# Performance work log

Hardware: AMD Instinct MI355X
Metric: run time of the kernel (lower is better)

Reference implementation:

```python
import jax
import jax.numpy as jnp
from jax import lax

D_MODEL = 1024
BATCH = 4
SEQ = 4096
DEPTH = 4
DEC_BATCH = 128
DEC_SEQ = 4

MIX_WIDTH = D_MODEL
HEAD_DIM = 64
ATTN_WIDTH = D_MODEL // 2
N_HEADS = ATTN_WIDTH // HEAD_DIM
N_KV_HEADS = 2
GQA_GROUP = N_HEADS // N_KV_HEADS
KV_WIDTH = N_KV_HEADS * HEAD_DIM
WINDOW = 128
BLOCK_Q = 128
RWKV_WIDTH = D_MODEL // 4
RWKV_HEAD = 64
RWKV_HEADS = RWKV_WIDTH // RWKV_HEAD
LORA_W = 64
LORA_A = 64
LORA_G = 128
RWKV_PROJ = 3 * RWKV_WIDTH + LORA_W + LORA_A + LORA_G
LRU_WIDTH = D_MODEL // 4
LRU_BLOCKS = 4
LRU_BLOCK = LRU_WIDTH // LRU_BLOCKS
CONV_W = 4
LRU_C = 8.0
IN_COLS = ATTN_WIDTH + 2 * KV_WIDTH + RWKV_PROJ + 2 * LRU_WIDTH
IN_SPLITS = (ATTN_WIDTH, ATTN_WIDTH + KV_WIDTH, ATTN_WIDTH + 2 * KV_WIDTH,
             ATTN_WIDTH + 2 * KV_WIDTH + RWKV_PROJ, ATTN_WIDTH + 2 * KV_WIDTH + RWKV_PROJ + LRU_WIDTH)
RWKV_SPLITS = (RWKV_WIDTH, 2 * RWKV_WIDTH, 3 * RWKV_WIDTH, 3 * RWKV_WIDTH + LORA_W,
               3 * RWKV_WIDTH + LORA_W + LORA_A)
D_FF = -(-(8 * D_MODEL) // (3 * 256)) * 256
PLE_DIM = 256
RMS_EPS = 1e-6
GN_EPS = 64e-5


def rmsnorm(x, g):
    xf = x.astype(jnp.float32)
    y = xf * lax.rsqrt(jnp.mean(xf * xf, -1, keepdims=True) + RMS_EPS)
    return (y * g.astype(jnp.float32)).astype(x.dtype)


def _sink_probs(s, sink, mask):
    s = jnp.where(mask, s, -jnp.inf)
    m = jnp.maximum(jnp.max(s, -1, keepdims=True), sink)
    e = jnp.exp(s - m)
    return e / (jnp.sum(e, -1, keepdims=True) + jnp.exp(sink - m))


def swa_prompt(q, k, v, sinks):
    b, t = q.shape[:2]
    nb = t // BLOCK_Q
    qb = q.reshape(b, nb, BLOCK_Q, N_KV_HEADS, GQA_GROUP, HEAD_DIM)
    kb = k.reshape(b, nb, BLOCK_Q, N_KV_HEADS, HEAD_DIM)
    vb = v.reshape(b, nb, BLOCK_Q, N_KV_HEADS, HEAD_DIM)
    pad = ((0, 0), (1, 0), (0, 0), (0, 0), (0, 0))
    k_ext = jnp.concatenate([jnp.pad(kb[:, :-1], pad), kb], axis=2)
    v_ext = jnp.concatenate([jnp.pad(vb[:, :-1], pad), vb], axis=2)
    s = jnp.einsum('bnqhgd,bnkhd->bhgnqk', qb, k_ext,
                   preferred_element_type=jnp.float32) * (HEAD_DIM ** -0.5)
    qi = jnp.arange(BLOCK_Q)[:, None] + BLOCK_Q
    kj = jnp.arange(2 * BLOCK_Q)[None, :]
    d = qi - kj
    blk = jnp.arange(nb)[:, None, None]
    mask = (d >= 0) & (d <= WINDOW) & ((blk > 0) | (kj >= BLOCK_Q))
    sink = sinks.astype(jnp.float32).reshape(N_KV_HEADS, GQA_GROUP)[None, :, :, None, None, None]
    p = _sink_probs(s, sink, mask)
    o = jnp.einsum('bhgnqk,bnkhd->bnqhgd', p.astype(v.dtype), v_ext)
    return o.reshape(b, t, ATTN_WIDTH)


def swa_sample(q, k, v, ck, cv, sinks):
    b, tn = q.shape[:2]
    k_all = jnp.concatenate([ck.astype(k.dtype), k], axis=1)
    v_all = jnp.concatenate([cv.astype(v.dtype), v], axis=1)
    qg = q.reshape(b, tn, N_KV_HEADS, GQA_GROUP, HEAD_DIM)
    s = jnp.einsum('bqhgd,bkhd->bhgqk', qg, k_all,
                   preferred_element_type=jnp.float32) * (HEAD_DIM ** -0.5)
    d = (jnp.arange(tn)[:, None] + WINDOW) - jnp.arange(WINDOW + tn)[None, :]
    mask = (d >= 0) & (d <= WINDOW)
    sink = sinks.astype(jnp.float32).reshape(N_KV_HEADS, GQA_GROUP)[None, :, :, None, None]
    p = _sink_probs(s, sink, mask)
    o = jnp.einsum('bhgqk,bkhd->bqhgd', p.astype(v.dtype), v_all)
    return o.reshape(b, tn, ATTN_WIDTH), k_all[:, tn:], v_all[:, tn:]


def rwkv7_mix(proj, shift0, wkv0, lw):
    b, t = proj.shape[:2]
    f32 = jnp.float32
    prev = jnp.concatenate([shift0[:, None].astype(proj.dtype), proj[:, :-1]], axis=1)
    xs = proj + (prev - proj) * lw['rwkv_mu']
    r, k, v, xw, xa, xg = jnp.split(xs, RWKV_SPLITS, axis=-1)
    w_log = -jax.nn.softplus(-(lw['rwkv_w0'] + jnp.tanh(xw) @ lw['rwkv_w_up']).astype(f32)) - 0.5
    decay = jnp.exp(-jnp.exp(w_log))
    a = jax.nn.sigmoid((lw['rwkv_a0'] + xa @ lw['rwkv_a_up']).astype(f32))
    g = (jax.nn.sigmoid(xg) @ lw['rwkv_g_up']).astype(f32)

    def heads(z):
        return z.astype(f32).reshape(b, t, RWKV_HEADS, RWKV_HEAD)

    kk = heads(k * lw['rwkv_k_k'])
    kk = kk * lax.rsqrt(jnp.maximum(jnp.sum(kk * kk, -1, keepdims=True), 1e-24))
    k2 = k.astype(f32) * (1.0 + (a - 1.0) * lw['rwkv_k_a'].astype(f32))
    r_h, k_h, v_h, w_h, a_h = heads(r), heads(k2), heads(v), heads(decay), heads(a)

    def step(S, inp):
        r_t, w_t, k_t, v_t, kk_t, b_t = inp
        S = (S * w_t[:, :, None, :]
             - jnp.einsum('bhvk,bhk->bhv', S, kk_t)[..., None] * b_t[:, :, None, :]
             + v_t[..., None] * k_t[:, :, None, :])
        return S, jnp.einsum('bhvk,bhk->bhv', S, r_t)

    seq = tuple(jnp.moveaxis(z, 1, 0) for z in (r_h, w_h, k_h, v_h, kk, kk * a_h))
    wkv, y = lax.scan(step, wkv0.astype(f32), seq)
    y = jnp.moveaxis(y, 0, 1)
    mean = jnp.mean(y, -1, keepdims=True)
    var = jnp.mean(jnp.square(y - mean), -1, keepdims=True)
    y = (y - mean) * lax.rsqrt(var + GN_EPS)
    y = y.reshape(b, t, RWKV_WIDTH) * lw['rwkv_ln_w'] + lw['rwkv_ln_b']
    bonus = jnp.sum(r_h * k_h * lw['rwkv_r_k'].astype(f32), -1, keepdims=True) * v_h
    y = y + bonus.reshape(b, t, RWKV_WIDTH)
    return (y * g).astype(proj.dtype), proj[:, -1], wkv


def rglru_mix(xb, gb, conv0, h0, lw):
    b, t = xb.shape[:2]
    f32 = jnp.float32
    ext = jnp.concatenate([conv0.astype(xb.dtype), xb], axis=1)
    xc = lw['lru_conv_b'] + sum(ext[:, j:j + t] * lw['lru_conv_w'][j] for j in range(CONV_W))
    xh = xc.reshape(b, t, LRU_BLOCKS, LRU_BLOCK)
    r = jax.nn.sigmoid((jnp.einsum('bthi,hij->bthj', xh, lw['lru_w_a']).reshape(b, t, LRU_WIDTH)
                        + lw['lru_b_a']).astype(f32))
    i = jax.nn.sigmoid((jnp.einsum('bthi,hij->bthj', xh, lw['lru_w_i']).reshape(b, t, LRU_WIDTH)
                        + lw['lru_b_i']).astype(f32))
    log_a = LRU_C * r * jax.nn.log_sigmoid(lw['lru_L'].astype(f32))
    a = jnp.exp(log_a)
    u = jnp.sqrt(-jnp.expm1(2.0 * log_a)) * (i * xc.astype(f32))
    u = u.at[:, 0].add(a[:, 0] * h0.astype(f32))

    def combine(c1, c2):
        a1, b1 = c1
        a2, b2 = c2
        return a1 * a2, a2 * b1 + b2

    _, h = lax.associative_scan(combine, (a, u), axis=1)
    out = (h * jax.nn.gelu(gb.astype(f32))).astype(xb.dtype)
    return out, ext[:, -(CONV_W - 1):], h[:, -1]


def _layer(x, p, st, lw, sample):
    b, t = x.shape[:2]
    ck, cv, sh0, wkv0, conv0, h0 = st
    h = rmsnorm(x, lw['norm_mix_pre'])
    proj = h @ lw['w_in'] + lw['b_in']
    q, k, v, pb, xb, gb = jnp.split(proj, IN_SPLITS, axis=-1)
    q = q.reshape(b, t, N_HEADS, HEAD_DIM)
    k = k.reshape(b, t, N_KV_HEADS, HEAD_DIM)
    v = v.reshape(b, t, N_KV_HEADS, HEAD_DIM)
    if sample:
        o_a, nk, nv = swa_sample(q, k, v, ck, cv, lw['attn_sinks'])
    else:
        o_a = swa_prompt(q, k, v, lw['attn_sinks'])
        nk, nv = k[:, -WINDOW:], v[:, -WINDOW:]
    o_b, nsh, nwkv = rwkv7_mix(pb, sh0, wkv0, lw)
    o_c, nconv, nh = rglru_mix(xb, gb, conv0, h0, lw)
    mix = jnp.concatenate([o_a, o_b, o_c], axis=-1) @ lw['w_out'] + lw['b_out']
    x = x + rmsnorm(mix, lw['norm_mix_post'])
    f = rmsnorm(x, lw['norm_ffn_pre'])
    f = (jax.nn.silu(f @ lw['ffn_w_gate']) * (f @ lw['ffn_w_up'])) @ lw['ffn_w_down']
    x = x + rmsnorm(f, lw['norm_ffn_post'])
    x = x + jax.nn.sigmoid(x @ lw['ple_gate_w']) * (p @ lw['ple_w'])
    return x, (nk, nv, nsh, nwkv, nconv, nh)


def setup_inputs(seed: int = 0) -> dict:
    key = jax.random.key(seed)
    ks = jax.random.split(key, 64)
    cnt = iter(range(64))

    def nrm(shape, scale):
        return jax.random.normal(ks[next(cnt)], shape, jnp.float32) * scale

    def unif(shape, lo, hi):
        return jax.random.uniform(ks[next(cnt)], shape, jnp.float32, lo, hi)

    def gain(shape):
        return 1.0 + nrm(shape, 0.05)

    L = DEPTH
    inp = {}
    inp['x_prompt'] = nrm((BATCH, SEQ, D_MODEL), 1.0)
    inp['x_sample'] = nrm((DEC_BATCH, DEC_SEQ, D_MODEL), 1.0)
    inp['cache_k'] = nrm((L, DEC_BATCH, WINDOW, N_KV_HEADS, HEAD_DIM), 1.0)
    inp['cache_v'] = nrm((L, DEC_BATCH, WINDOW, N_KV_HEADS, HEAD_DIM), 1.0)
    inp['state_shift'] = nrm((L, DEC_BATCH, RWKV_PROJ), 1.0)
    inp['state_wkv'] = nrm((L, DEC_BATCH, RWKV_HEADS, RWKV_HEAD, RWKV_HEAD), 0.3)
    inp['state_conv'] = nrm((L, DEC_BATCH, CONV_W - 1, LRU_WIDTH), 1.0)
    inp['state_lru'] = nrm((L, DEC_BATCH, LRU_WIDTH), 0.5)
    inp['p_prompt'] = nrm((L, BATCH, SEQ, PLE_DIM), 1.0)
    inp['p_sample'] = nrm((L, DEC_BATCH, DEC_SEQ, PLE_DIM), 1.0)
    inp['norm_mix_pre'] = gain((L, D_MODEL))
    inp['norm_mix_post'] = gain((L, D_MODEL))
    inp['norm_ffn_pre'] = gain((L, D_MODEL))
    inp['norm_ffn_post'] = gain((L, D_MODEL))
    inp['w_in'] = nrm((L, D_MODEL, IN_COLS), D_MODEL ** -0.5)
    inp['b_in'] = nrm((L, IN_COLS), 0.02)
    inp['attn_sinks'] = nrm((L, N_HEADS), 1.0)
    inp['rwkv_mu'] = unif((L, RWKV_PROJ), 0.0, 1.0)
    inp['rwkv_w0'] = nrm((L, RWKV_WIDTH), 1.0)
    inp['rwkv_w_up'] = nrm((L, LORA_W, RWKV_WIDTH), 0.1)
    inp['rwkv_a0'] = nrm((L, RWKV_WIDTH), 0.5)
    inp['rwkv_a_up'] = nrm((L, LORA_A, RWKV_WIDTH), 0.1)
    inp['rwkv_g_up'] = nrm((L, LORA_G, RWKV_WIDTH), LORA_G ** -0.5)
    inp['rwkv_k_k'] = 0.85 + nrm((L, RWKV_WIDTH), 0.05)
    inp['rwkv_k_a'] = gain((L, RWKV_WIDTH))
    inp['rwkv_r_k'] = nrm((L, RWKV_HEADS, RWKV_HEAD), 0.1)
# ... rest of the reference not shown
```

## Files before the change

### kernel.hip

```cpp
#include <hip/hip_runtime.h>
#include <hip/hip_cooperative_groups.h>
#include <cstdio>
#include <cstdint>
#include <cstddef>
#include <cmath>
namespace cg = cooperative_groups;
namespace pg8 {
#define PG8_LAS __attribute__((address_space(3)))
typedef unsigned short bf16_t;
typedef short bf16x8 __attribute__((ext_vector_type(8)));
typedef float f32x4 __attribute__((ext_vector_type(4)));
typedef unsigned u32x4 __attribute__((ext_vector_type(4)));
constexpr int BM = 256, BK = 64, HALF = 128, HTB = HALF * BK * 2  , STAGE_BYTES = 8 * HTB, NXCD = 8, WGM = 8;

__host__ __device__ __forceinline__ int lds_byte(int r, int c) { const int st = (r >> 4) * 2 + (c >> 5), rr = r & 15, cc = c & 31, ob = rr * 64 + cc * 2; return st * 1024 + (ob ^ (((ob >> 9) & 1) << 5)); }
__host__ __device__ __forceinline__ void stage_rc(int b, int& R, int& C) { const int st = b / 1024, sb = b % 1024, swz = sb ^ (((sb >> 9) & 1) << 5); R = (st >> 1) * 16 + swz / 64; C = (st & 1) * 32 + (swz % 64) / 2; }
__host__ __device__ __forceinline__ int perm32(int rho) { const int n = rho >> 4, i = rho & 15; return 8 * (i >> 2) + 4 * n + (i & 3); }

struct Unit { int pm, pn; };
struct Gemm { const bf16_t* A; const bf16_t* Bt; int M, N, K; };

struct StaticOrder {
    int nM, nN, nwg, G, c;
    __host__ __device__ void init(int M, int N, int G_, int c_) { nM = M / BM; nN = N / BM; nwg = nM * nN; G = G_; c = c_; }
// ... 121 lines not shown
            PG8_BAR; PG8_WAIT_L(0); PG8_MMA(0, 1, At, B1); PG8_BAR;
            PG8_LDA(At, 0, 1); PG8_STAGE(PG8_SA(0, 0), a2, voffA);
            PG8_BAR; PG8_WAIT_L(0); PG8_MMA(1, 0, At, B0); PG8_BAR; PG8_SCHED;
            PG8_STAGE(PG8_SB(0, 1), b2 + hstep, voffB);
            PG8_WAIT_V(6); PG8_BAR; PG8_MMA(1, 1, At, B1); PG8_BAR;
            PG8_LDB(B0, 1, 0); PG8_SCHED; PG8_LDA(At, 1, 0); PG8_STAGE(PG8_SA(0, 1), a2 + hstep, voffA);
            PG8_WAIT_L(8); PG8_BAR; PG8_WAIT_L(0); PG8_MMA(0, 0, At, B0); PG8_BAR; PG8_SCHED;
            PG8_LDB(B1, 1, 1); PG8_STAGE(PG8_SB(1, 0), b3, voffB);
            PG8_BAR; PG8_WAIT_L(0); PG8_MMA(0, 1, At, B1); PG8_BAR;
            PG8_LDA(At, 1, 1); PG8_STAGE(PG8_SA(1, 0), a3, voffA);
            PG8_BAR; PG8_WAIT_L(0); PG8_MMA(1, 0, At, B0); PG8_BAR; PG8_SCHED;
            PG8_STAGE(PG8_SB(1, 1), b3 + hstep, voffB);
            PG8_WAIT_V(6); PG8_BAR; PG8_MMA(1, 1, At, B1); PG8_BAR;
            }
        }
        if constexpr (ALIGN_EPI) { if (wr == 0) PG8_BAR; }
        if constexpr (!Epi::AFTER_DRAIN) { E(acc, cur, wr, wc, fr, fq); S.done(cur); }
        if (!has_next) break;
#pragma unroll
        for (int a = 0; a < 2; ++a)
#pragma unroll
            for (int b = 0; b < 2; ++b)
#pragma unroll
                for (int m = 0; m < 4; ++m)
#pragma unroll
                    for (int n = 0; n < 2; ++n) acc[a][b][m][n] = (f32x4){0.f, 0.f, 0.f, 0.f};
        cur = nxt; cA = nA; cB = nB; ++ui;
        if constexpr (ALIGN_EPI) { if (wr == 1) PG8_BAR; }
    }
    PG8_WAIT_V(0);
    if constexpr (!ALIGN_EPI) { if (wr == 0) PG8_BAR; }
    PG8_BAR;
    if constexpr (Epi::AFTER_DRAIN) { E.fused(acc, cur, wr, wc, fr, fq, lds, wid, lane); S.done(cur); }
#undef PG8_SA
#undef PG8_SB
#undef PG8_STAGE
#undef PG8_LDA
#undef PG8_LDB
#undef PG8_MMA
#undef PG8_WAIT_V
#undef PG8_WAIT_L
#undef PG8_BAR
#undef PG8_SCHED
}
}
namespace mk {
typedef pg8::bf16_t bf16;
typedef pg8::f32x4 f32x4;
typedef pg8::u32x4 u32x4;
typedef pg8::bf16x8 bf16x8;
typedef pg8::Unit Unit;
typedef float f32x16 __attribute__((ext_vector_type(16)));
typedef unsigned u32x2 __attribute__((ext_vector_type(2)));
#define LAS __attribute__((address_space(3)))
#define LDS_WAIT() asm volatile("s_waitcnt lgkmcnt(0)" ::: "memory")

constexpr int DM = 1024, T = 4096, NBP = 4, MP = NBP * T, DB = 128, DS = 4, MS = DB * DS, M = MP + MS, NL = 4;
constexpr int INC = 2304, DFF = 2816, K2 = 512, N2 = 1280, PLE = 256;
constexpr int C_K = 512, C_V = 640, C_RW = 768, C_XB = 1792, C_GB = 2048;

constexpr size_t SZ_WIN = (size_t)INC * DM * 2, SZ_W2 = (size_t)N2 * K2 * 2, SZ_WOUT = (size_t)DM * DM * 2, SZ_WGU = (size_t)2 * DFF * DM * 2,
                 SZ_WD = (size_t)DM * DFF * 2, SZ_WPG = (size_t)DM * DM * 2, SZ_WP = (size_t)DM * PLE * 2;
constexpr size_t O_WIN = 0, O_W2 = O_WIN + SZ_WIN, O_WOUT = O_W2 + SZ_W2, O_WGU = O_WOUT + SZ_WOUT, O_WD = O_WGU + SZ_WGU, O_WPG = O_WD + SZ_WD,
                 O_WP = O_WPG + SZ_WPG, WL = O_WP + SZ_WP;
constexpr size_t WS_W = 1u << 20, SZ_PBL = (size_t)M * PLE * 2, WS_PB = WS_W + NL * WL, SZ_ACT = (size_t)M * DM * 2, WS_HN = WS_PB + NL * SZ_PBL,
                 WS_R1 = WS_HN + SZ_ACT, SZ_R1 = (size_t)M * INC * 2, WS_R2 = WS_R1 + SZ_R1, SZ_F256 = (size_t)M * 256 * 4, WS_R3 = WS_R2 + 7 * SZ_F256,
                 WS_END = WS_R3 + 3 * SZ_F256;
static_assert(WL % 256 == 0 && SZ_R1 >= (size_t)M * DM * 4 && 7 * SZ_F256 >= (size_t)M * DFF * 2, "ws map");

constexpr size_t OUT_Y = 0, OUT_KP = (size_t)M * DM, OUT_VP = OUT_KP + (size_t)NL * NBP * 128 * 128, OUT_SHP = OUT_VP + (size_t)NL * NBP * 128 * 128,
                 OUT_WKVP = OUT_SHP + (size_t)NL * NBP * 1024, OUT_CVP = OUT_WKVP + (size_t)NL * NBP * 4 * 4096, OUT_LRP = OUT_CVP + (size_t)NL * NBP * 768,
                 OUT_KS = OUT_LRP + (size_t)NL * NBP * 256, OUT_VS = OUT_KS + (size_t)NL * DB * 128 * 128, OUT_SHS = OUT_VS + (size_t)NL * DB * 128 * 128,
                 OUT_WKVS = OUT_SHS + (size_t)NL * DB * 1024, OUT_CVS = OUT_WKVS + (size_t)NL * DB * 4 * 4096, OUT_LRS = OUT_CVS + (size_t)NL * DB * 768,
                 OUT_END = OUT_LRS + (size_t)NL * DB * 256;

enum { I_XP = 0, I_XS, I_CK, I_CV, I_SSH, I_SWKV, I_SCV, I_SLRU, I_PP, I_PS, I_NMPRE, I_NMPOST, I_NFPRE, I_NFPOST, I_WIN, I_BIN, I_SINK, I_MU, I_W0, I_WUP,
       I_A0, I_AUP, I_GUP, I_KK, I_KA, I_RK, I_LNW, I_LNB, I_CW, I_CB, I_WA, I_BA, I_WI, I_BI, I_L, I_WOUT, I_BOUT, I_WG, I_WU, I_WDN, I_PW, I_PGW, N_IN };

__device__ __forceinline__ unsigned f2bf(float f) { unsigned u = __float_as_uint(f); return (u + 0x7fffu + ((u >> 16) & 1u)) >> 16; }
__device__ __forceinline__ unsigned pk2(float lo, float hi) { return f2bf(lo) | (f2bf(hi) << 16); }
__device__ __forceinline__ float bflo(unsigned w) { return __uint_as_float(w << 16); }
__device__ __forceinline__ float bfhi(unsigned w) { return __uint_as_float(w & 0xffff0000u); }
__device__ __forceinline__ float bf1(bf16 b) { return __uint_as_float((unsigned)b << 16); }
__device__ __forceinline__ f32x4 ld_bf4(const bf16* p) { const u32x2 w = *(const u32x2*)p; return (f32x4){bflo(w.x), bfhi(w.x), bflo(w.y), bfhi(w.y)}; }
__device__ __forceinline__ void st_bf4(bf16* p, f32x4 v) { u32x2 w; w.x = pk2(v.x, v.y); w.y = pk2(v.z, v.w); *(u32x2*)p = w; }
__device__ __forceinline__ float sigm(float x) { return 1.f / (1.f + __expf(-x)); }
__device__ __forceinline__ float tanh_(float x) { return 1.f - 2.f / (__expf(2.f * x) + 1.f); }
__device__ __forceinline__ float gelu_t(float x) { return 0.5f * x * (1.f + tanh_(0.7978845608f * (x + 0.044715f * x * x * x))); }
__device__ __forceinline__ float wave_sum(float v) {
#pragma unroll
    for (int o = 1; o < 64; o <<= 1) v += __shfl_xor(v, o);
    return v;
}
template <int CTRL> __device__ __forceinline__ float dppf(float x) { return __builtin_bit_cast(float, __builtin_amdgcn_mov_dpp(__builtin_bit_cast(int, x), CTRL, 0xf, 0xf, true)); }
__device__ __forceinline__ float red16(float x) { x += dppf<0xB1>(x); x += dppf<0x4E>(x); x += dppf<0x141>(x); x += dppf<0x128>(x); return x; }
__device__ __forceinline__ float dot4(f32x4 a, f32x4 b) { return (a.x * b.x + a.y * b.y) + (a.z * b.z + a.w * b.w); }

struct EpiF32 {
    static constexpr bool PERM = false, AFTER_DRAIN = false;
    float* O; int ldc; const float* bias;
    __device__ __forceinline__ void operator()(const f32x4 (&acc)[2][2][4][2], const Unit& u, int wr, int wc, int fr, int fq) const {
        asm volatile("" : "+v"(fr), "+v"(fq));
        const int row0 = u.pm * 256 + wr * 64 + fr, col0 = u.pn * 256 + wc * 32 + 4 * fq;
        f32x4 bv[2][2];
#pragma unroll
        for (int bj = 0; bj < 2; ++bj)
#pragma unroll
            for (int n = 0; n < 2; ++n) bv[bj][n] = bias ? *(const f32x4*)(bias + col0 + bj * 128 + n * 16) : (f32x4){0.f, 0.f, 0.f, 0.f};
#pragma unroll
        for (int ai = 0; ai < 2; ++ai)
#pragma unroll
            for (int m = 0; m < 4; ++m) { float* rowp = O + (size_t)(row0 + ai * 128 + m * 16) * ldc + col0;
#pragma unroll
                for (int bj = 0; bj < 2; ++bj)
#pragma unroll
                    for (int n = 0; n < 2; ++n) *(f32x4*)(rowp + bj * 128 + n * 16) = acc[ai][bj][m][n] + bv[bj][n]; }
    }
};
struct EpiPle {
    static constexpr bool PERM = false, AFTER_DRAIN = false;
    float* X; const float* PP;
    __device__ __forceinline__ void operator()(const f32x4 (&acc)[2][2][4][2], const Unit& u, int wr, int wc, int fr, int fq) const {
        asm volatile("" : "+v"(fr), "+v"(fq));
        const int row0 = u.pm * 256 + wr * 64 + fr, col0 = u.pn * 256 + wc * 32 + 4 * fq;
#pragma unroll
        for (int ai = 0; ai < 2; ++ai)
#pragma unroll
            for (int m = 0; m < 4; ++m) { const size_t off = (size_t)(row0 + ai * 128 + m * 16) * DM + col0;
#pragma unroll
                for (int bj = 0; bj < 2; ++bj)
#pragma unroll
                    for (int n = 0; n < 2; ++n) { const size_t o = off + bj * 128 + n * 16; const f32x4 x = *(const f32x4*)(X + o), p = *(const f32x4*)(PP + o), a = acc[ai][bj][m][n];
                        *(f32x4*)(X + o) = (f32x4){x.x + sigm(a.x) * p.x, x.y + sigm(a.y) * p.y, x.z + sigm(a.z) * p.z, x.w + sigm(a.w) * p.w}; }
                asm volatile("" ::: "memory"); }
    }
};
struct EpiSwiglu {
    static constexpr bool PERM = true, AFTER_DRAIN = false;
    bf16* O;
    __device__ __forceinline__ void operator()(const f32x4 (&acc)[2][2][4][2], const Unit& u, int wr, int wc, int fr, int fq) const {
        asm volatile("" : "+v"(fr), "+v"(fq));
        const int row0 = u.pm * 256 + wr * 64 + fr, col0 = u.pn * 128 + wc * 32 + 8 * fq;
#pragma unroll
        for (int ai = 0; ai < 2; ++ai)
#pragma unroll
            for (int m = 0; m < 4; ++m) { bf16* p = O + (size_t)(row0 + ai * 128 + m * 16) * DFF + col0;
                const f32x4 g0 = acc[ai][0][m][0], g1 = acc[ai][0][m][1], u0 = acc[ai][1][m][0], u1 = acc[ai][1][m][1];
                u32x4 w; w.x = pk2(g0.x * sigm(g0.x) * u0.x, g0.y * sigm(g0.y) * u0.y); w.y = pk2(g0.z * sigm(g0.z) * u0.z, g0.w * sigm(g0.w) * u0.w);
// ... 195 lines not shown
    const bf16* PROJ = (const bf16*)(C.ws + WS_R1);
    float* R = (float*)(C.ws + WS_R2); float* Ks = R + (size_t)M * 256; float* V = Ks + (size_t)M * 256; float* KK = V + (size_t)M * 256;
    bf16* A2 = (bf16*)(C.ws + WS_R3);
    const int lane = C.lane, c4 = 4 * lane;
    for (int m = C.gw; m < M; m += C.NGW) {
        const bool samp = m >= MP; int b, t;
        if (!samp) { b = m >> 12; t = m & 4095; } else { b = (m - MP) >> 2; t = (m - MP) & 3; }
        const bf16* pr = PROJ + (size_t)m * INC;
#pragma unroll
        for (int cg = 0; cg < 4; ++cg) {
            const int col = 256 * cg + c4;
            const f32x4 cur = ld_bf4(pr + C_RW + col); f32x4 prv = (f32x4){0.f, 0.f, 0.f, 0.f};
            if (t > 0) prv = ld_bf4(pr - INC + C_RW + col);
            else if (samp) prv = *(const f32x4*)(INP(I_SSH) + ((size_t)l * DB + b) * 1024 + col);
            const f32x4 mu = *(const f32x4*)(INP(I_MU) + l * 1024 + col);
            const f32x4 xs = cur + (prv - cur) * mu;
            if (cg == 0) *(f32x4*)(R + (size_t)m * 256 + c4) = xs;
            else if (cg == 1) { *(f32x4*)(Ks + (size_t)m * 256 + c4) = xs; f32x4 kk = xs * *(const f32x4*)(INP(I_KK) + l * 256 + c4);
                const float ss = red16(dot4(kk, kk)); kk = kk * rsqrtf(fmaxf(ss, 1e-24f)); *(f32x4*)(KK + (size_t)m * 256 + c4) = kk; }
            else if (cg == 2) *(f32x4*)(V + (size_t)m * 256 + c4) = xs;
            else { f32x4 o;
                if (lane < 16) o = (f32x4){tanh_(xs.x), tanh_(xs.y), tanh_(xs.z), tanh_(xs.w)};
                else if (lane < 32) o = xs;
                else o = (f32x4){sigm(xs.x), sigm(xs.y), sigm(xs.z), sigm(xs.w)};
                st_bf4(A2 + (size_t)m * K2 + c4, o); }
        }
        f32x4 xc = *(const f32x4*)(INP(I_CB) + l * 256 + c4);
#pragma unroll
        for (int j = 0; j < 4; ++j) { const int tt = t - 3 + j; f32x4 val = (f32x4){0.f, 0.f, 0.f, 0.f};
            if (tt >= 0) val = ld_bf4(pr + (ptrdiff_t)(j - 3) * INC + C_XB + c4);
            else if (samp) val = *(const f32x4*)(INP(I_SCV) + (((size_t)l * DB + b) * 3 + (tt + 3)) * 256 + c4);
            xc = xc + val * *(const f32x4*)(INP(I_CW) + ((size_t)l * 4 + j) * 256 + c4); }
        st_bf4(A2 + (size_t)m * K2 + 256 + c4, xc);
    }
    const int gt = C.bid * 512 + C.tid, NT = C.G * 512;
    float* out = C.out;
    for (int e = gt; e < 2 * NBP * 128 * 128; e += NT) {
        const int kv = e / (NBP * 16384), r = e % (NBP * 16384), b = r >> 14, rr = (r >> 7) & 127, c = r & 127;
        out[(kv ? OUT_VP : OUT_KP) + (size_t)l * NBP * 16384 + r] = bf1(PROJ[(size_t)(b * T + T - 128 + rr) * INC + (kv ? C_V : C_K) + c]);
    }
    for (int e = gt; e < NBP * 1024; e += NT) { const int b = e >> 10, c = e & 1023; out[OUT_SHP + (size_t)l * NBP * 1024 + e] = bf1(PROJ[(size_t)(b * T + T - 1) * INC + C_RW + c]); }
    for (int e = gt; e < DB * 1024; e += NT) { const int b = e >> 10, c = e & 1023; out[OUT_SHS + (size_t)l * DB * 1024 + e] = bf1(PROJ[(size_t)(MP + 4 * b + 3) * INC + C_RW + c]); }
    for (int e = gt; e < NBP * 768; e += NT) { const int b = e / 768, j = (e % 768) >> 8, c = e & 255; out[OUT_CVP + (size_t)l * NBP * 768 + e] = bf1(PROJ[(size_t)(b * T + T - 3 + j) * INC + C_XB + c]); }
    for (int e = gt; e < DB * 768; e += NT) { const int b = e / 768, j = (e % 768) >> 8, c = e & 255; out[OUT_CVS + (size_t)l * DB * 768 + e] = bf1(PROJ[(size_t)(MP + 4 * b + 1 + j) * INC + C_XB + c]); }
}

struct RwkvPtrs { const float *R, *K, *V, *KK, *BV, *W; float* YR; };
__device__ __forceinline__ void rwkv_step(f32x4& s, const f32x4 w, const f32x4 kk, const f32x4 bv, const f32x4 k2, const f32x4 r, const float v, float& y) {
    const float sa = red16(dot4(s, kk));
    s = s * w + (k2 * v - bv * sa);
    y = red16(dot4(s, r));
}
__device__ __forceinline__ void rwkv_prompt(const Ctx& C, const RwkvPtrs& P, int wg, float* wkv_out  ) {
    constexpr int TC = 32, VEC = TC * 64 * 4, BUF = 5 * VEC + TC * 16 * 4;
    const int chain = wg >> 2, b = chain >> 2, h = chain & 3, qr = wg & 3, tid = C.tid, lane = C.lane, wave = C.wave;
    const size_t m0 = (size_t)b * T;
    const float* src[5] = {P.W, P.KK, P.BV, P.K, P.R};
    const int lstep = tid >> 4, lq = tid & 15;
    const int vstep = tid >> 2, vq = tid & 3;
    f32x4 st[5], stv;
    f32x4 s = (f32x4){0.f, 0.f, 0.f, 0.f};
    const int row = 16 * qr + 4 * wave + (lane >> 4), cq = lane & 15;
#define RW_LOAD(c) do { _Pragma("unroll") for (int i = 0; i < 5; ++i) st[i] = *(const f32x4*)(src[i] + (m0 + (size_t)(c) * TC + lstep) * 256 + h * 64 + 4 * lq); \
        if (tid < 128) stv = *(const f32x4*)(P.V + (m0 + (size_t)(c) * TC + vstep) * 256 + h * 64 + 16 * qr + 4 * vq); } while (0)
#define RW_STORE(bufi) do { LAS unsigned char* bb = C.lds + (bufi) * BUF; _Pragma("unroll") for (int i = 0; i < 5; ++i) *(LAS f32x4*)(bb + i * VEC + (lstep * 64 + 4 * lq) * 4) = st[i]; \
        if (tid < 128) *(LAS f32x4*)(bb + 5 * VEC + (vstep * 16 + 4 * vq) * 4) = stv; } while (0)
    RW_LOAD(0); RW_STORE(0); __syncthreads();
    for (int c = 0; c < T / TC; ++c) {
        if (c + 1 < T / TC) RW_LOAD(c + 1);
        if (wave < 4) {
            const LAS unsigned char* bb = C.lds + (c & 1) * BUF;
#pragma unroll 4
            for (int i = 0; i < TC; ++i) {
                const f32x4 w = *(const LAS f32x4*)(bb + 0 * VEC + (i * 64 + 4 * cq) * 4), kk = *(const LAS f32x4*)(bb + 1 * VEC + (i * 64 + 4 * cq) * 4),
                            bv = *(const LAS f32x4*)(bb + 2 * VEC + (i * 64 + 4 * cq) * 4), k2 = *(const LAS f32x4*)(bb + 3 * VEC + (i * 64 + 4 * cq) * 4),
                            r = *(const LAS f32x4*)(bb + 4 * VEC + (i * 64 + 4 * cq) * 4);
                const float v = *(const LAS float*)(bb + 5 * VEC + (i * 16 + 4 * wave + (lane >> 4)) * 4);
                float y; rwkv_step(s, w, kk, bv, k2, r, v, y);
                if (cq == 0) P.YR[(m0 + (size_t)c * TC + i) * 256 + h * 64 + row] = y;
            }
        }
        if (c + 1 < T / TC) RW_STORE((c + 1) & 1);
        __syncthreads();
    }
#undef RW_LOAD
#undef RW_STORE
    if (wave < 4) *(f32x4*)(wkv_out + (((size_t)b * 4 + h) * 64 + row) * 64 + 4 * cq) = s;
}
__device__ __forceinline__ void rwkv_sample_item(const RwkvPtrs& P, int item, const float* wkv_in, float* wkv_out, int lane) {
    const int rg = item & 15, h = (item >> 4) & 3, b = item >> 6, row = 4 * rg + (lane >> 4), cq = lane & 15;
    const size_t so = (((size_t)b * 4 + h) * 64 + row) * 64 + 4 * cq;
    f32x4 s = *(const f32x4*)(wkv_in + so);
#pragma unroll
    for (int i = 0; i < DS; ++i) { const size_t m = (size_t)MP + 4 * b + i, o = m * 256 + h * 64 + 4 * cq;
        float y; rwkv_step(s, *(const f32x4*)(P.W + o), *(const f32x4*)(P.KK + o), *(const f32x4*)(P.BV + o), *(const f32x4*)(P.K + o), *(const f32x4*)(P.R + o), P.V[m * 256 + h * 64 + row], y);
        if (cq == 0) P.YR[m * 256 + h * 64 + row] = y; }
    *(f32x4*)(wkv_out + so) = s;
}
__device__ __forceinline__ void lru_prompt_item(const Ctx& C, int item, const float* AL, const float* U, const bf16* PROJ, bf16* MIXCAT, float* lru_out  ) {
    const int b = item >> 4, c = (item & 15) * 16 + (C.tid & 15), seg = C.tid >> 4; constexpr int SL = T / 32;
    const size_t m0 = (size_t)b * T + (size_t)seg * SL;
    LAS float* sA = (LAS float*)C.lds; LAS float* sH = sA + 512;
    float Ap = 1.f, H = 0.f;
#pragma unroll 8
    for (int i = 0; i < SL; ++i) { const float a = AL[(m0 + i) * 256 + c], u = U[(m0 + i) * 256 + c]; H = a * H + u; Ap *= a; }
    sA[C.tid] = Ap; sH[C.tid] = H;
    __syncthreads();
    float h = 0.f;
    for (int sp = 0; sp < seg; ++sp) h = sA[sp * 16 + (C.tid & 15)] * h + sH[sp * 16 + (C.tid & 15)];
#pragma unroll 8
    for (int i = 0; i < SL; ++i) { const float a = AL[(m0 + i) * 256 + c], u = U[(m0 + i) * 256 + c]; h = a * h + u;
        const float gb = bf1(PROJ[(m0 + i) * INC + C_GB + c]); MIXCAT[(m0 + i) * DM + 768 + c] = (bf16)f2bf(h * gelu_t(gb)); }
    if (seg == 31) lru_out[b * 256 + c] = h;
    __syncthreads();
}
__device__ __forceinline__ void swa_prompt_item(const Ctx& C, int item, const bf16* PROJ, bf16* MIXCAT, const float* sinks  ) {
    constexpr int KP = 72, VP = 264;
    const int kvh = item & 1, n = (item >> 1) & 31, b = item >> 6, tid = C.tid, lane = C.lane, wave = C.wave;
    LAS bf16* Ks = (LAS bf16*)C.lds; LAS bf16* Vt = Ks + 256 * KP;
    const size_t rowq0 = (size_t)b * T + (size_t)n * 128;
    { const int key = tid >> 1, hf = tid & 1; size_t kr = rowq0 + key; kr = (kr >= 128 + (size_t)b * T) ? kr - 128 : kr;
        const bf16* kp = PROJ + kr * INC + C_K + kvh * 64 + hf * 32;
#pragma unroll
        for (int i = 0; i < 4; ++i) *(LAS u32x4*)(Ks + key * KP + hf * 32 + 8 * i) = *(const u32x4*)(kp + 8 * i);
#pragma unroll
        for (int i = 0; i < 4; ++i) { const int ch = tid + 512 * i, vk = ch >> 3, d0 = (ch & 7) * 8; size_t vr = rowq0 + vk; vr = (vr >= 128 + (size_t)b * T) ? vr - 128 : vr;
            const u32x4 w = *(const u32x4*)(PROJ + vr * INC + C_V + kvh * 64 + d0);
            Vt[(d0 + 0) * VP + vk] = (bf16)(w.x & 0xffff); Vt[(d0 + 1) * VP + vk] = (bf16)(w.x >> 16); Vt[(d0 + 2) * VP + vk] = (bf16)(w.y & 0xffff); Vt[(d0 + 3) * VP + vk] = (bf16)(w.y >> 16);
            Vt[(d0 + 4) * VP + vk] = (bf16)(w.z & 0xffff); Vt[(d0 + 5) * VP + vk] = (bf16)(w.z >> 16); Vt[(d0 + 6) * VP + vk] = (bf16)(w.w & 0xffff); Vt[(d0 + 7) * VP + vk] = (bf16)(w.w >> 16); } }
    __syncthreads();
    const int q = lane & 31, hi = lane >> 5;
#pragma unroll 1
    for (int qi = 0; qi < 2; ++qi) {
        const int qt = wave * 2 + qi, g = qt >> 2, j = qt & 3, hh = kvh * 4 + g;
        const size_t qrow = rowq0 + 32 * j + q;
        bf16x8 qf[4];
#pragma unroll
        for (int dk = 0; dk < 4; ++dk) qf[dk] = *(const bf16x8*)(PROJ + qrow * INC + hh * 64 + 16 * dk + 8 * hi);
        f32x16 sc[5];
#pragma unroll
// ... 66 lines not shown
#pragma unroll
        for (int o = 1; o < 32; o <<= 1) sum += __shfl_xor(sum, o);
        const float inv = 1.f / (sum + __expf(sink - mx));
#pragma unroll
        for (int k5 = 0; k5 < 5; ++k5) { const int key = kl + 32 * k5; if (key < 136) Pf[qr * 136 + key] = sc[k5] * inv; } }
    __syncthreads();
    { const int qr = tid >> 5, d = (tid & 31) * 2, i = qr >> 2, g = qr & 3; float o0 = 0.f, o1 = 0.f;
#pragma unroll 4
        for (int key = 0; key < 132; ++key) { const float p = Pf[qr * 136 + key]; o0 += p * Vf[key * 64 + d]; o1 += p * Vf[key * 64 + d + 1]; }
        *(unsigned*)(MIXCAT + ((size_t)MP + 4 * b + i) * DM + (kvh * 4 + g) * 64 + d) = pk2(o0, o1); }
    __syncthreads();
}

__device__ __forceinline__ void s_phase(const Ctx& C, const Args& A, int l) {
    const bf16* PROJ = (const bf16*)(C.ws + WS_R1); bf16* MIXCAT = (bf16*)(C.ws + WS_HN);
    float* R = (float*)(C.ws + WS_R2); const size_t S = (size_t)M * 256;
    RwkvPtrs P{R, R + S, R + 2 * S, R + 3 * S, R + 4 * S, R + 5 * S, (float*)(C.ws + WS_R3)};
    const float* AL = (const float*)(C.ws + WS_R3) + S; const float* U = AL + S;
    float* out = C.out;
    constexpr int NSCAN = 64;
    if (C.bid < NSCAN) { rwkv_prompt(C, P, C.bid, out + OUT_WKVP + (size_t)l * NBP * 4 * 4096); return; }
    constexpr int N0 = 256, N1 = N0 + 64, N2_ = N1 + 256, N3 = N2_ + 1024, N4 = N3 + 64;
    for (int it = C.bid - NSCAN; it < N4; it += C.G - NSCAN) {
        if (it < N0) swa_prompt_item(C, it, PROJ, MIXCAT, INP(I_SINK) + l * 8);
        else if (it < N1) lru_prompt_item(C, it - N0, AL, U, PROJ, MIXCAT, out + OUT_LRP + (size_t)l * NBP * 256);
        else if (it < N2_) swa_sample_item(C, it - N1, PROJ, MIXCAT, INP(I_SINK) + l * 8, INP(I_CK) + (size_t)l * DB * 16384, INP(I_CV) + (size_t)l * DB * 16384,
                                          out + OUT_KS + (size_t)l * DB * 16384, out + OUT_VS + (size_t)l * DB * 16384);
        else if (it < N3) rwkv_sample_item(P, (it - N2_) * 8 + C.wave, INP(I_SWKV) + (size_t)l * DB * 4 * 4096, out + OUT_WKVS + (size_t)l * DB * 4 * 4096, C.lane);
        else { const int e = (it - N3) * 512 + C.tid, b = e >> 8, c = e & 255; float h = INP(I_SLRU)[((size_t)l * DB + b) * 256 + c];
#pragma unroll
            for (int i = 0; i < DS; ++i) { const size_t m = (size_t)MP + 4 * b + i; h = AL[m * 256 + c] * h + U[m * 256 + c];
                MIXCAT[m * DM + 768 + c] = (bf16)f2bf(h * gelu_t(bf1(PROJ[m * INC + C_GB + c]))); }
            out[OUT_LRS + ((size_t)l * DB + b) * 256 + c] = h; }
    }
}

__device__ __forceinline__ void e3_post(const Ctx& C, const Args& A, int l) {
    const float* R = (const float*)(C.ws + WS_R2); const size_t S = (size_t)M * 256;
    const float *K = R + S, *V = R + 2 * S, *G = R + 6 * S, *YR = (const float*)(C.ws + WS_R3);
    bf16* MIXCAT = (bf16*)(C.ws + WS_HN); const int c4 = 4 * C.lane;
    const f32x4 lw = *(const f32x4*)(INP(I_LNW) + l * 256 + c4), lb = *(const f32x4*)(INP(I_LNB) + l * 256 + c4), rk = *(const f32x4*)(INP(I_RK) + l * 256 + c4);
    for (int m = C.gw; m < M; m += C.NGW) {
        const size_t o = (size_t)m * 256 + c4;
        const f32x4 y = *(const f32x4*)(YR + o), r = *(const f32x4*)(R + o), k = *(const f32x4*)(K + o), v = *(const f32x4*)(V + o), g = *(const f32x4*)(G + o);
        const float mean = red16((y.x + y.y) + (y.z + y.w)) * (1.f / 64.f); const f32x4 d = y - mean;
        const float var = red16(dot4(d, d)) * (1.f / 64.f); const float rs = rsqrtf(var + 64e-5f);
        const float bonus = red16(dot4(r * k, rk));
        st_bf4(MIXCAT + (size_t)m * DM + 512 + c4, (d * rs * lw + lb + v * bonus) * g);
    }
}
constexpr int LDS_BYTES = 131072 + 64;
#ifndef MK_MULTI
#define MK_MULTI 0
#endif
enum { PH_P0 = 0, PH_G1, PH_E1, PH_G2, PH_S, PH_E3, PH_G3, PH_E4, PH_G4, PH_G5, PH_E5, PH_G6, PH_E0, PH_N };

__device__ __forceinline__ Ctx make_ctx(int wave0, LAS unsigned char* lds) {
    Ctx D; int z_ = 0; asm volatile("" : "+v"(z_)); int ln_ = __builtin_amdgcn_mbcnt_hi(-1, __builtin_amdgcn_mbcnt_lo(-1, z_));
    D.lane = ln_; D.wave = wave0; D.tid = wave0 * 64 + ln_;
    int b_ = blockIdx.x; asm volatile("" : "+s"(b_)); D.bid = b_; D.gw = b_ * 8 + wave0; D.G = gridDim.x; D.NGW = D.G * 8;
    D.lds = lds; D.out = (float*)inp_ld(N_IN); D.ws = (unsigned char*)inp_ld(N_IN + 1);
    return D;
}
template <int PH> __device__ __forceinline__ void run_phase(const Args& A, int wave0, LAS unsigned char* lds, int l_in) {
    const Ctx C = make_ctx(wave0, lds);
    int l = l_in; asm volatile("" : "+s"(l));
    unsigned char* ws = C.ws; unsigned char* wl = ws + WS_W + (size_t)l * WL; (void)wl;
    bf16* HN = (bf16*)(ws + WS_HN); float* MIX = (float*)(ws + WS_R1); float* R2 = (float*)(ws + WS_R2); float* R3 = (float*)(ws + WS_R3); float* X = C.out;
    const size_t S = (size_t)M * 256; (void)HN; (void)MIX; (void)R2; (void)R3; (void)X; (void)S;
    if constexpr (PH == PH_P0) p0_prologue(C, A);
    if constexpr (PH == PH_G1) {
        pg8::Gemm g{HN, (const bf16*)(wl + O_WIN), M, INC, DM}; pg8::StaticOrder So; So.init(M, INC, C.G, C.bid);
        pg8::EpiBf16<0> E{(bf16*)(ws + WS_R1), INC, INP(I_BIN) + (size_t)l * INC, 0, 0, 1.f};
        pg8::gemm_phase<pg8::EpiBf16<0>, pg8::StaticOrder, true, true>(C.lds, g, So, E, C.tid); }
    if constexpr (PH == PH_E1) e1_prep(C, A, l);
    if constexpr (PH == PH_G2) {
        pg8::Gemm g{(const bf16*)(ws + WS_R3), (const bf16*)(wl + O_W2), M, N2, K2}; pg8::StaticOrder So; So.init(M, N2, C.G, C.bid);
        EpiMix E{INP(I_W0) + l * 256, INP(I_A0) + l * 256, INP(I_KA) + l * 256, INP(I_BA) + l * 256, INP(I_BI) + l * 256, INP(I_L) + l * 256,
                 R2 + 5 * S, R2 + 1 * S, R2 + 3 * S, R2 + 4 * S, R2 + 6 * S, R3 + S, R3 + 2 * S, (const bf16*)(ws + WS_R3)};
        pg8::gemm_phase<EpiMix, pg8::StaticOrder, true, true>(C.lds, g, So, E, C.tid); }
    if constexpr (PH == PH_S) s_phase(C, A, l);
    if constexpr (PH == PH_E3) e3_post(C, A, l);
    if constexpr (PH == PH_G3) {
        pg8::Gemm g{HN, (const bf16*)(wl + O_WOUT), M, DM, DM}; pg8::StaticOrder So; So.init(M, DM, C.G, C.bid);
        EpiF32 E{MIX, DM, INP(I_BOUT) + (size_t)l * DM};
        pg8::gemm_phase<EpiF32, pg8::StaticOrder, true, true>(C.lds, g, So, E, C.tid); }
    if constexpr (PH == PH_E4)
        for (int m = C.gw; m < M; m += C.NGW) row_update(MIX + (size_t)m * DM, INP(I_NMPOST) + l * DM, X + (size_t)m * DM, INP(I_NFPRE) + l * DM, HN + (size_t)m * DM, C.lane);
    if constexpr (PH == PH_G4) {
        pg8::Gemm g{HN, (const bf16*)(wl + O_WGU), M, 2 * DFF, DM}; pg8::StaticOrder So; So.init(M, 2 * DFF, C.G, C.bid);
        EpiSwiglu E{(bf16*)(ws + WS_R2)};
        pg8::gemm_phase<EpiSwiglu, pg8::StaticOrder, true, true>(C.lds, g, So, E, C.tid); }
    if constexpr (PH == PH_G5) {
        pg8::Gemm g{(const bf16*)(ws + WS_R2), (const bf16*)(wl + O_WD), M, DM, DFF}; pg8::StaticOrder So; So.init(M, DM, C.G, C.bid);
        EpiF32 E{MIX, DM, nullptr};
        pg8::gemm_phase<EpiF32, pg8::StaticOrder, true, true>(C.lds, g, So, E, C.tid); }
    if constexpr (PH == PH_E5)
        for (int m = C.gw; m < M; m += C.NGW) row_update(MIX + (size_t)m * DM, INP(I_NFPOST) + l * DM, X + (size_t)m * DM, nullptr, HN + (size_t)m * DM, C.lane);
    if constexpr (PH == PH_G6) {
        pg8::StaticOrder So; So.init(M, DM, C.G, C.bid);
        { pg8::Gemm g{(const bf16*)(ws + WS_PB + (size_t)l * SZ_PBL), (const bf16*)(wl + O_WP), M, DM, PLE}; EpiF32 E{R2, DM, nullptr};
          pg8::gemm_phase<EpiF32, pg8::StaticOrder, true, true>(C.lds, g, So, E, C.tid); }
        { pg8::Gemm g{HN, (const bf16*)(wl + O_WPG), M, DM, DM}; EpiPle E{X, R2};
          pg8::gemm_phase<EpiPle, pg8::StaticOrder, true, true>(C.lds, g, So, E, C.tid); } }
    if constexpr (PH == PH_E0)
        for (int m = C.gw; m < M; m += C.NGW) row_norm(X + (size_t)m * DM, INP(I_NMPRE) + (l + 1) * DM, HN + (size_t)m * DM, nullptr, C.lane);
}

#if MK_MULTI
template <int PH> __global__ void __launch_bounds__(512, 2) mk_one(Args A, int l) {
    extern __shared__ __attribute__((aligned(16))) unsigned char lds_raw[];
    const int wave0 = __builtin_amdgcn_readfirstlane((int)threadIdx.x >> 6);
    run_phase<PH>(A, wave0, (LAS unsigned char*)lds_raw, l);
}
#else
__global__ void __launch_bounds__(512, 2) mk_fwd(Args A) {
    extern __shared__ __attribute__((aligned(16))) unsigned char lds_raw[];
    cg::grid_group grid = cg::this_grid();
    const int wave0 = __builtin_amdgcn_readfirstlane((int)threadIdx.x >> 6);
    LAS unsigned char* lds = (LAS unsigned char*)lds_raw;
    if (threadIdx.x < 16) ((LAS unsigned*)lds)[131072 / 4 + threadIdx.x] = 0u;
    __syncthreads();
    const unsigned xbar_x = __builtin_amdgcn_readfirstlane(xcd_barrier_post((unsigned*)inp_ld(N_IN + 1), (volatile LAS unsigned*)(lds + 131072), (int)threadIdx.x).x);
#define GRID_BAR() do { int z_ = 0; asm volatile("" : "+v"(z_)); int ln_ = __builtin_amdgcn_mbcnt_hi(-1, __builtin_amdgcn_mbcnt_lo(-1, z_)); XcdBarrier xb_; xb_.bar = (unsigned*)inp_ld(N_IN + 1); xb_.x = xbar_x; \
        xb_.st = (volatile LAS unsigned*)(lds + 131072); xcd_barrier(xb_, wave0 * 64 + ln_); } while (0)
    run_phase<PH_P0>(A, wave0, lds, 0);
    grid.sync();
#pragma unroll 1
    for (int l = 0; l < NL; ++l) {
        run_phase<PH_G1>(A, wave0, lds, l); GRID_BAR();
        run_phase<PH_E1>(A, wave0, lds, l); GRID_BAR();
        run_phase<PH_G2>(A, wave0, lds, l); GRID_BAR();
        run_phase<PH_S>(A, wave0, lds, l); GRID_BAR();
        run_phase<PH_E3>(A, wave0, lds, l); GRID_BAR();
        run_phase<PH_G3>(A, wave0, lds, l); GRID_BAR();
        run_phase<PH_E4>(A, wave0, lds, l); GRID_BAR();
        run_phase<PH_G4>(A, wave0, lds, l); GRID_BAR();
        run_phase<PH_G5>(A, wave0, lds, l); GRID_BAR();
        run_phase<PH_E5>(A, wave0, lds, l); GRID_BAR();
        run_phase<PH_G6>(A, wave0, lds, l);
        if (l + 1 < NL) { GRID_BAR(); run_phase<PH_E0>(A, wave0, lds, l); GRID_BAR(); }
    }
}
#endif
}

#if MK_MULTI
template <int PH> static void launch_one(const mk::Args& a, int l, int grid, hipStream_t stream) {
    static bool attr = false;
    if (!attr) { (void)hipFuncSetAttribute((const void*)mk::mk_one<PH>, hipFuncAttributeMaxDynamicSharedMemorySize, mk::LDS_BYTES); attr = true; }
    hipLaunchKernelGGL(mk::mk_one<PH>, dim3(grid), dim3(512), mk::LDS_BYTES, stream, a, l);
}
#endif
extern "C" void kernel_launch(void* const* d_in, const int* in_sizes, int n_in, void* d_out, int out_size, void* d_ws, size_t ws_size, hipStream_t stream) {
    using namespace mk;
    static int grid = 0;
    if (grid == 0) {
        if (n_in != N_IN || (size_t)out_size != OUT_END || ws_size < WS_END) {
            fprintf(stderr, "kernel_launch: shape mismatch: n_in %d (want %d), out %d (want %zu), ws %zu (want >= %zu); nothing launched\n", n_in, (int)N_IN, out_size, (size_t)OUT_END, ws_size, (size_t)WS_END);
            grid = -1; return; }
        int dev = 0, cus = 0;
        (void)hipGetDevice(&dev); (void)hipDeviceGetAttribute(&cus, hipDeviceAttributeMultiprocessorCount, dev);
#if !MK_MULTI
        int per_cu = 0;
        if (hipFuncSetAttribute((const void*)mk_fwd, hipFuncAttributeMaxDynamicSharedMemorySize, LDS_BYTES) != hipSuccess) { fprintf(stderr, "kernel_launch: hipFuncSetAttribute failed\n"); grid = -1; return; }
        if (hipOccupancyMaxActiveBlocksPerMultiprocessor(&per_cu, (const void*)mk_fwd, 512, LDS_BYTES) != hipSuccess || per_cu < 1) fprintf(stderr, "kernel_launch: note: occupancy query gave %d\n", per_cu);
        (void)hipGetLastError();
#endif
        grid = cus;
        if (grid < 128) { fprintf(stderr, "kernel_launch: %d CUs: too few for this kernel\n", grid); grid = -1; return; }
    }
    if (grid < 0) return;
    Args a{};
    for (int i = 0; i < N_IN; ++i) a.in[i] = (const float*)d_in[i];
    a.out = (float*)d_out; a.ws = (unsigned char*)d_ws;
#if MK_MULTI
    launch_one<PH_P0>(a, 0, grid, stream);
    for (int l = 0; l < NL; ++l) {
        launch_one<PH_G1>(a, l, grid, stream); launch_one<PH_E1>(a, l, grid, stream); launch_one<PH_G2>(a, l, grid, stream); launch_one<PH_S>(a, l, grid, stream);
        launch_one<PH_E3>(a, l, grid, stream); launch_one<PH_G3>(a, l, grid, stream); launch_one<PH_E4>(a, l, grid, stream); launch_one<PH_G4>(a, l, grid, stream);
        launch_one<PH_G5>(a, l, grid, stream); launch_one<PH_E5>(a, l, grid, stream); launch_one<PH_G6>(a, l, grid, stream);
        if (l + 1 < NL) launch_one<PH_E0>(a, l, grid, stream);
    }
#else
    if (hipMemsetAsync(d_ws, 0, 65536, stream) != hipSuccess) { fprintf(stderr, "kernel_launch: hipMemsetAsync failed\n"); return; }
    void* args[] = {&a};
    const hipError_t e = hipLaunchCooperativeKernel((const void*)mk_fwd, dim3(grid), dim3(512), args, LDS_BYTES, stream);
    if (e != hipSuccess) fprintf(stderr, "kernel_launch: cooperative launch failed: %s (grid %d)\n", hipGetErrorString(e), grid);
#endif
}
```

Baseline: 6.470 ms.

## Restructure RWKV prompt scan with precomputed dot products and software-pipelined LDS reads

The RWKV-7 prompt recurrence is rewritten so the k·r and b·r dot products and the w*r product are precomputed when staging each chunk into LDS. Next-step operands are prefetched from LDS inside the serial loop, and the two remaining reductions are fused into one interleaved DPP sequence. Outputs are buffered in LDS and written to global memory coalesced during the next chunk instead of one lane per row each step. This shortens the serial critical path of the scan. It also adds an MK_DUP debug macro that repeats phases, which is off by default.

```diff
diff --git a/kernel.hip b/kernel.hip
--- a/kernel.hip
+++ b/kernel.hip
@@ -197,6 +197,7 @@
 typedef pg8::Unit Unit;
 typedef float f32x16 __attribute__((ext_vector_type(16)));
 typedef unsigned u32x2 __attribute__((ext_vector_type(2)));
+typedef float f32x2 __attribute__((ext_vector_type(2)));
 #define LAS __attribute__((address_space(3)))
 #define LDS_WAIT() asm volatile("s_waitcnt lgkmcnt(0)" ::: "memory")
 
@@ -239,6 +240,17 @@
 }
 template <int CTRL> __device__ __forceinline__ float dppf(float x) { return __builtin_bit_cast(float, __builtin_amdgcn_mov_dpp(__builtin_bit_cast(int, x), CTRL, 0xf, 0xf, true)); }
 __device__ __forceinline__ float red16(float x) { x += dppf<0xB1>(x); x += dppf<0x4E>(x); x += dppf<0x141>(x); x += dppf<0x128>(x); return x; }
+__device__ __forceinline__ void red16x2(float& p, float& q) {
+    asm volatile("v_add_f32_dpp %0, %0, %0 quad_perm:[1,0,3,2] row_mask:0xf bank_mask:0xf bound_ctrl:1\n\t"
+                 "v_add_f32_dpp %1, %1, %1 quad_perm:[1,0,3,2] row_mask:0xf bank_mask:0xf bound_ctrl:1\n\ts_nop 0\n\t"
+                 "v_add_f32_dpp %0, %0, %0 quad_perm:[2,3,0,1] row_mask:0xf bank_mask:0xf bound_ctrl:1\n\t"
+                 "v_add_f32_dpp %1, %1, %1 quad_perm:[2,3,0,1] row_mask:0xf bank_mask:0xf bound_ctrl:1\n\ts_nop 0\n\t"
+                 "v_add_f32_dpp %0, %0, %0 row_half_mirror row_mask:0xf bank_mask:0xf bound_ctrl:1\n\t"
+                 "v_add_f32_dpp %1, %1, %1 row_half_mirror row_mask:0xf bank_mask:0xf bound_ctrl:1\n\ts_nop 0\n\t"
+                 "v_add_f32_dpp %0, %0, %0 row_ror:8 row_mask:0xf bank_mask:0xf bound_ctrl:1\n\t"
+                 "v_add_f32_dpp %1, %1, %1 row_ror:8 row_mask:0xf bank_mask:0xf bound_ctrl:1\n\ts_nop 1"
+                 : "+v"(p), "+v"(q));
+}
 __device__ __forceinline__ float dot4(f32x4 a, f32x4 b) { return (a.x * b.x + a.y * b.y) + (a.z * b.z + a.w * b.w); }
 
 struct EpiF32 {
@@ -540,40 +552,57 @@
     y = red16(dot4(s, r));
 }
 __device__ __forceinline__ void rwkv_prompt(const Ctx& C, const RwkvPtrs& P, int wg, float* wkv_out  ) {
-    constexpr int TC = 32, VEC = TC * 64 * 4, BUF = 5 * VEC + TC * 16 * 4;
+    constexpr int TC = 32, VEC = TC * 64 * 4, O_V = 5 * VEC, O_CC = O_V + TC * 16 * 4, BUF = O_CC + TC * 8, O_Y = 2 * BUF, O_DUMP = O_Y + 2 * TC * 64;
     const int chain = wg >> 2, b = chain >> 2, h = chain & 3, qr = wg & 3, tid = C.tid, lane = C.lane, wave = C.wave;
     const size_t m0 = (size_t)b * T;
-    const float* src[5] = {P.W, P.KK, P.BV, P.K, P.R};
     const int lstep = tid >> 4, lq = tid & 15;
     const int vstep = tid >> 2, vq = tid & 3;
-    f32x4 st[5], stv;
+    f32x4 st[5], stv; float c1 = 0.f, c2 = 0.f;
     f32x4 s = (f32x4){0.f, 0.f, 0.f, 0.f};
     const int row = 16 * qr + 4 * wave + (lane >> 4), cq = lane & 15;
-#define RW_LOAD(c) do { _Pragma("unroll") for (int i = 0; i < 5; ++i) st[i] = *(const f32x4*)(src[i] + (m0 + (size_t)(c) * TC + lstep) * 256 + h * 64 + 4 * lq); \
+#define RW_LOAD(c) do { const size_t o_ = (m0 + (size_t)(c) * TC + lstep) * 256 + h * 64 + 4 * lq; \
+        st[0] = *(const f32x4*)(P.W + o_); st[1] = *(const f32x4*)(P.KK + o_); st[2] = *(const f32x4*)(P.BV + o_); st[3] = *(const f32x4*)(P.K + o_); st[4] = *(const f32x4*)(P.R + o_); \
         if (tid < 128) stv = *(const f32x4*)(P.V + (m0 + (size_t)(c) * TC + vstep) * 256 + h * 64 + 16 * qr + 4 * vq); } while (0)
-#define RW_STORE(bufi) do { LAS unsigned char* bb = C.lds + (bufi) * BUF; _Pragma("unroll") for (int i = 0; i < 5; ++i) *(LAS f32x4*)(bb + i * VEC + (lstep * 64 + 4 * lq) * 4) = st[i]; \
-        if (tid < 128) *(LAS f32x4*)(bb + 5 * VEC + (vstep * 16 + 4 * vq) * 4) = stv; } while (0)
+#define RW_STORE(bufi) do { LAS unsigned char* bb = C.lds + (bufi) * BUF; c1 = red16(dot4(st[3], st[4])); c2 = red16(dot4(st[2], st[4])); st[4] = st[4] * st[0]; \
+        _Pragma("unroll") for (int i = 0; i < 5; ++i) *(LAS f32x4*)(bb + i * VEC + (lstep * 64 + 4 * lq) * 4) = st[i]; \
+        if (lq == 0) { *(LAS float*)(bb + O_CC + lstep * 8) = c1; *(LAS float*)(bb + O_CC + lstep * 8 + 4) = c2; } \
+        if (tid < 128) *(LAS f32x4*)(bb + O_V + (vstep * 16 + 4 * vq) * 4) = stv; } while (0)
     RW_LOAD(0); RW_STORE(0); __syncthreads();
     for (int c = 0; c < T / TC; ++c) {
+        if (c > 0) P.YR[(m0 + (size_t)(c - 1) * TC + lstep) * 256 + h * 64 + 16 * qr + lq] = *(const LAS float*)(C.lds + O_Y + ((c - 1) & 1) * (TC * 64) + (lstep * 16 + lq) * 4);
         if (c + 1 < T / TC) RW_LOAD(c + 1);
         if (wave < 4) {
-            const LAS unsigned char* bb = C.lds + (c & 1) * BUF;
-#pragma unroll 4
+            const LAS unsigned char* bb = C.lds + (c & 1) * BUF; LAS float* yb = (LAS float*)(C.lds + O_Y + (c & 1) * (TC * 64));
+            const int vo = O_V + (4 * wave + (lane >> 4)) * 4, lo = 16 * cq;
+            LAS unsigned char* ya = (cq == 0) ? (LAS unsigned char*)(yb + 4 * wave + (lane >> 4)) : (C.lds + O_DUMP + C.tid * 4);
+            f32x4 w = *(const LAS f32x4*)(bb + 0 * VEC + lo), kk = *(const LAS f32x4*)(bb + 1 * VEC + lo), bv = *(const LAS f32x4*)(bb + 2 * VEC + lo),
+                  k2 = *(const LAS f32x4*)(bb + 3 * VEC + lo), wr = *(const LAS f32x4*)(bb + 4 * VEC + lo);
+            float v = *(const LAS float*)(bb + vo), a1 = *(const LAS float*)(bb + O_CC), a2 = *(const LAS float*)(bb + O_CC + 4);
+            float yprev = 0.f;
+#pragma unroll 8
             for (int i = 0; i < TC; ++i) {
-                const f32x4 w = *(const LAS f32x4*)(bb + 0 * VEC + (i * 64 + 4 * cq) * 4), kk = *(const LAS f32x4*)(bb + 1 * VEC + (i * 64 + 4 * cq) * 4),
-                            bv = *(const LAS f32x4*)(bb + 2 * VEC + (i * 64 + 4 * cq) * 4), k2 = *(const LAS f32x4*)(bb + 3 * VEC + (i * 64 + 4 * cq) * 4),
-                            r = *(const LAS f32x4*)(bb + 4 * VEC + (i * 64 + 4 * cq) * 4);
-                const float v = *(const LAS float*)(bb + 5 * VEC + (i * 16 + 4 * wave + (lane >> 4)) * 4);
-                float y; rwkv_step(s, w, kk, bv, k2, r, v, y);
-                if (cq == 0) P.YR[(m0 + (size_t)c * TC + i) * 256 + h * 64 + row] = y;
+                if (i > 0) *(LAS float*)(ya + (i - 1) * 64) = yprev;
+                const int in = (i + 1 < TC) ? i + 1 : i;
+                const f32x4 nw = *(const LAS f32x4*)(bb + 0 * VEC + in * 256 + lo), nkk = *(const LAS f32x4*)(bb + 1 * VEC + in * 256 + lo), nbv = *(const LAS f32x4*)(bb + 2 * VEC + in * 256 + lo),
+                            nk2 = *(const LAS f32x4*)(bb + 3 * VEC + in * 256 + lo), nwr = *(const LAS f32x4*)(bb + 4 * VEC + in * 256 + lo);
+                const float nv = *(const LAS float*)(bb + vo + in * 64), na1 = *(const LAS float*)(bb + O_CC + in * 8), na2 = *(const LAS float*)(bb + O_CC + in * 8 + 4);
+                f32x2 pa = s.xy * kk.xy, pq = s.xy * wr.xy; pa = s.zw * kk.zw + pa; pq = s.zw * wr.zw + pq;
+                float sa = pa.x + pa.y, qs = pq.x + pq.y; asm volatile("s_nop 1" ::: ); red16x2(sa, qs);
+                const float y = qs + v * a1 - sa * a2;
+                s = s * w + (k2 * v - bv * sa);
+                yprev = y;
+                w = nw; kk = nkk; bv = nbv; k2 = nk2; wr = nwr; v = nv; a1 = na1; a2 = na2;
             }
+            *(LAS float*)(ya + (TC - 1) * 64) = yprev;
         }
         if (c + 1 < T / TC) RW_STORE((c + 1) & 1);
         __syncthreads();
     }
+    P.YR[(m0 + (size_t)(T / TC - 1) * TC + lstep) * 256 + h * 64 + 16 * qr + lq] = *(const LAS float*)(C.lds + O_Y + ((T / TC - 1) & 1) * (TC * 64) + (lstep * 16 + lq) * 4);
 #undef RW_LOAD
 #undef RW_STORE
     if (wave < 4) *(f32x4*)(wkv_out + (((size_t)b * 4 + h) * 64 + row) * 64 + 4 * cq) = s;
+    __syncthreads();
 }
 __device__ __forceinline__ void rwkv_sample_item(const RwkvPtrs& P, int item, const float* wkv_in, float* wkv_out, int lane) {
     const int rg = item & 15, h = (item >> 4) & 3, b = item >> 6, row = 4 * rg + (lane >> 4), cq = lane & 15;
@@ -746,6 +775,9 @@
 constexpr int LDS_BYTES = 131072 + 64;
 #ifndef MK_MULTI
 #define MK_MULTI 0
+#endif
+#ifndef MK_DUP
+#define MK_DUP 0
 #endif
 enum { PH_P0 = 0, PH_G1, PH_E1, PH_G2, PH_S, PH_E3, PH_G3, PH_E4, PH_G4, PH_G5, PH_E5, PH_G6, PH_E0, PH_N };
 
@@ -822,18 +854,10 @@
     grid.sync();
 #pragma unroll 1
     for (int l = 0; l < NL; ++l) {
-        run_phase<PH_G1>(A, wave0, lds, l); GRID_BAR();
-        run_phase<PH_E1>(A, wave0, lds, l); GRID_BAR();
-        run_phase<PH_G2>(A, wave0, lds, l); GRID_BAR();
-        run_phase<PH_S>(A, wave0, lds, l); GRID_BAR();
-        run_phase<PH_E3>(A, wave0, lds, l); GRID_BAR();
-        run_phase<PH_G3>(A, wave0, lds, l); GRID_BAR();
-        run_phase<PH_E4>(A, wave0, lds, l); GRID_BAR();
-        run_phase<PH_G4>(A, wave0, lds, l); GRID_BAR();
-        run_phase<PH_G5>(A, wave0, lds, l); GRID_BAR();
-        run_phase<PH_E5>(A, wave0, lds, l); GRID_BAR();
+#define RP(PH) do { run_phase<PH>(A, wave0, lds, l); GRID_BAR(); if (MK_DUP & (1 << PH)) { run_phase<PH>(A, wave0, lds, l); GRID_BAR(); } } while (0)
+        RP(PH_G1); RP(PH_E1); RP(PH_G2); RP(PH_S); RP(PH_E3); RP(PH_G3); RP(PH_E4); RP(PH_G4); RP(PH_G5); RP(PH_E5);
         run_phase<PH_G6>(A, wave0, lds, l);
-        if (l + 1 < NL) { GRID_BAR(); run_phase<PH_E0>(A, wave0, lds, l); GRID_BAR(); }
+        if (l + 1 < NL) { GRID_BAR(); RP(PH_E0); }
     }
 }
 #endif
```

Result: faster. 5.580 ms (-13.8%).
